# Performance work log

Hardware: AMD Instinct MI355X
Metric: run time of the kernel (lower is better)

## Reference

```python
"""Hybrid bidirectional encoder trunk (DEPTH interleaved layers) applied to two request
groups with the same weights.

Layer i uses token mixer (i mod 2): 0 -> windowed grouped-query attention (+-128 tokens,
per-head sink logit), 1 -> LongNet-style dilated attention with head groups
(window, dilation) = (128,1), (512,4), (2048,16), combined by softmax denominators.
Every layer: x += mixer(rmsnorm(x)); x += swiglu(rmsnorm(x)).
Both mixers use QK-norm and a shared T5 relative-position bias table.

Inputs : x_prompt (BATCH, SEQ, D_MODEL), x_sample (DEC_BATCH, DEC_SEQ, D_MODEL), weights.
Outputs: (y_prompt (BATCH, SEQ, D_MODEL), y_sample (DEC_BATCH, DEC_SEQ, D_MODEL)).
"""
import math
import jax, jax.numpy as jnp
from jax import lax
import numpy as np

D_MODEL = 1024
BATCH = 16
SEQ = 2048
DEPTH = 2
DEC_BATCH = 8
DEC_SEQ = 8192

N_HEADS = 16
N_KV_HEADS = 4
HEAD_DIM = D_MODEL // N_HEADS
Q_WIDTH = N_HEADS * HEAD_DIM
KV_WIDTH = N_KV_HEADS * HEAD_DIM
QKV_WIDTH = Q_WIDTH + 2 * KV_WIDTH
A_HALF_WINDOW = 128
A_BLOCK = 128
DILATED_GROUPS = ((128, 1), (512, 4), (2048, 16))
B_BLOCK = 64
NUM_BUCKETS = 32
MAX_DISTANCE = 1024
D_FF = ((8 * D_MODEL // 3 + 255) // 256) * 256
N_A_LAYERS = (DEPTH + 1) // 2
N_B_LAYERS = DEPTH // 2
EPS = 1e-6
NEG = -1e30


def rms_norm(x, g):
    xf = x.astype(jnp.float32)
    y = xf * lax.rsqrt(jnp.mean(xf * xf, axis=-1, keepdims=True) + EPS)
    return (y * g.astype(jnp.float32)).astype(x.dtype)


def t5_buckets(rel):
    """Bidirectional T5 bucketing of integer offsets rel = key_pos - query_pos (numpy, static)."""
    nb = NUM_BUCKETS // 2
    max_exact = nb // 2
    n = np.abs(rel)
    large = max_exact + (np.log(np.maximum(n, 1) / max_exact)
                         / math.log(MAX_DISTANCE / max_exact) * (nb - max_exact)).astype(np.int32)
    large = np.minimum(large, nb - 1)
    return ((rel > 0).astype(np.int32) * nb + np.where(n < max_exact, n, large)).astype(np.int32)


def relative_bias(rel_table, blk, dil):
    """Bias (H, blk, 3*blk) for a query block against its 3-block key window; token offset = dil * step offset."""
    qi = np.arange(blk)[:, None]
    kj = np.arange(3 * blk)[None, :]
    buckets = t5_buckets(dil * (kj - blk - qi))
    return jnp.take(rel_table, jnp.asarray(buckets), axis=0).transpose(2, 0, 1).astype(jnp.float32)


def banded_attention(q, k, v, bias, blk, half_window, sink):
    """Windowed GQA |i-j| <= half_window, in banded blocks of blk queries vs 3*blk keys.
    q (N, L, H, Dh); k, v (N, L, G, Dh); bias (H, blk, 3blk); sink (H,) or None.
    Returns o (N, L, H, Dh) float32 and log softmax denominator lse (N, L, H) float32."""
    N, L, H, Dh = q.shape
    G = k.shape[2]
    R = H // G
    nb = -(-L // blk)
    pad = nb * blk - L
    qp = jnp.pad(q, ((0, 0), (0, pad), (0, 0), (0, 0)))
    kp = jnp.pad(k, ((0, 0), (blk, blk + pad), (0, 0), (0, 0)))
    vp = jnp.pad(v, ((0, 0), (blk, blk + pad), (0, 0), (0, 0)))
    rel = np.arange(3 * blk)[None, :] - blk - np.arange(blk)[:, None]
    band = jnp.asarray(np.abs(rel) <= half_window)
    bias_g = bias.reshape(G, R, blk, 3 * blk)
    scale = Dh ** -0.5

    def one_block(n):
        start = n * blk
        qb = lax.dynamic_slice_in_dim(qp, start, blk, axis=1).reshape(N, blk, G, R, Dh).astype(jnp.float32)
        kb = lax.dynamic_slice_in_dim(kp, start, 3 * blk, axis=1).astype(jnp.float32)
        vb = lax.dynamic_slice_in_dim(vp, start, 3 * blk, axis=1).astype(jnp.float32)
        kpos = start - blk + jnp.arange(3 * blk)
        valid = jnp.logical_and(band, ((kpos >= 0) & (kpos < L))[None, :])
        s = jnp.einsum('nqgrd,nkgd->ngrqk', qb, kb) * scale + bias_g
        s = jnp.where(valid, s, NEG)
        lse = jax.nn.logsumexp(s, axis=-1)
        if sink is not None:
            lse = jnp.logaddexp(lse, sink.astype(jnp.float32).reshape(G, R)[None, :, :, None])
        p = jnp.exp(s - lse[..., None])
        o = jnp.einsum('ngrqk,nkgd->nqgrd', p, vb).reshape(N, blk, H, Dh)
        return o, lse.transpose(0, 3, 1, 2).reshape(N, blk, H)

    o, lse = lax.map(one_block, jnp.arange(nb))
    o = jnp.moveaxis(o, 0, 1).reshape(N, nb * blk, H, Dh)[:, :L]
    lse = jnp.moveaxis(lse, 0, 1).reshape(N, nb * blk, H)[:, :L]
    return o, lse


def split_heads(qkv_g, Bn, S):
    q = qkv_g[..., :Q_WIDTH].reshape(Bn, S, N_HEADS, HEAD_DIM)
    k = qkv_g[..., Q_WIDTH:Q_WIDTH + KV_WIDTH].reshape(Bn, S, N_KV_HEADS, HEAD_DIM)
    v = qkv_g[..., Q_WIDTH + KV_WIDTH:].reshape(Bn, S, N_KV_HEADS, HEAD_DIM)
    return q, k, v


def mixer_windowed(h, w_qkv, q_gain, k_gain, sink, w_o, rel_table):
    Bn, S, _ = h.shape
    q, k, v = split_heads(h @ w_qkv, Bn, S)
    q = rms_norm(q, q_gain)
    k = rms_norm(k, k_gain)
    bias = relative_bias(rel_table, A_BLOCK, 1)
    o, _ = banded_attention(q, k, v, bias, A_BLOCK, A_HALF_WINDOW, sink)
    return o.astype(h.dtype).reshape(Bn, S, Q_WIDTH) @ w_o


def mixer_dilated(h, w_qkv, q_gain, k_gain, w_o, rel_table):
    Bn, S, _ = h.shape
    qkv = h @ w_qkv
    outs, lses = [], []
    for gi, (window, dil) in enumerate(DILATED_GROUPS):
        q, k, v = split_heads(qkv[..., gi * QKV_WIDTH:(gi + 1) * QKV_WIDTH], Bn, S)
        q = rms_norm(q, q_gain[gi])
        k = rms_norm(k, k_gain[gi])
        Ls = S // dil
        fold = lambda t: t.reshape(Bn, Ls, dil, t.shape[2], HEAD_DIM).swapaxes(1, 2).reshape(Bn * dil, Ls, t.shape[2], HEAD_DIM)
        bias = relative_bias(rel_table, B_BLOCK, dil)
        o, lse = banded_attention(fold(q), fold(k), fold(v), bias, B_BLOCK, window // (2 * dil), None)
        outs.append(o.reshape(Bn, dil, Ls, N_HEADS, HEAD_DIM).swapaxes(1, 2).reshape(Bn, S, N_HEADS, HEAD_DIM))
        lses.append(lse.reshape(Bn, dil, Ls, N_HEADS).swapaxes(1, 2).reshape(Bn, S, N_HEADS))
    wts = jax.nn.softmax(jnp.stack(lses), axis=0)
    o = jnp.einsum('gbsh,gbshd->bshd', wts, jnp.stack(outs))
    return o.astype(h.dtype).reshape(Bn, S, Q_WIDTH) @ w_o


def swiglu(h, w_gate_up, w_down):
    gu = h @ w_gate_up
    return (jax.nn.silu(gu[..., :D_FF]) * gu[..., D_FF:]) @ w_down


def trunk(x, rel_table, norm_attn, norm_ffn, a_w_qkv, a_q_gain, a_k_gain, a_sink, a_w_o,
          b_w_qkv, b_q_gain, b_k_gain, b_w_o, ffn_w_gate_up, ffn_w_down):
    for i in range(DEPTH):
        h = rms_norm(x, norm_attn[i])
        j = i // 2
        if i % 2 == 0:
            x = x + mixer_windowed(h, a_w_qkv[j], a_q_gain[j], a_k_gain[j], a_sink[j], a_w_o[j], rel_table)
        else:
            x = x + mixer_dilated(h, b_w_qkv[j], b_q_gain[j], b_k_gain[j], b_w_o[j], rel_table)
        x = x + swiglu(rms_norm(x, norm_ffn[i]), ffn_w_gate_up[i], ffn_w_down[i])
    return x


def setup_inputs(seed: int = 0) -> dict:
    key = jax.random.key(seed)
    ks = jax.random.split(key, 16)
    f32 = jnp.float32
    nrm = lambda k, shape, s: jax.random.normal(k, shape, f32) * s
    n_grp = len(DILATED_GROUPS)
    return {
        "x_prompt": nrm(ks[0], (BATCH, SEQ, D_MODEL), 1.0),
        "x_sample": nrm(ks[1], (DEC_BATCH, DEC_SEQ, D_MODEL), 1.0),
        "rel_table": nrm(ks[2], (NUM_BUCKETS, N_HEADS), 0.5),
        "norm_attn": 1.0 + nrm(ks[3], (DEPTH, D_MODEL), 0.02),
        "norm_ffn": 1.0 + nrm(ks[4], (DEPTH, D_MODEL), 0.02),
        "a_w_qkv": nrm(ks[5], (N_A_LAYERS, D_MODEL, QKV_WIDTH), D_MODEL ** -0.5),
        "a_q_gain": 1.0 + nrm(ks[6], (N_A_LAYERS, HEAD_DIM), 0.02),
        "a_k_gain": 1.0 + nrm(ks[7], (N_A_LAYERS, HEAD_DIM), 0.02),
        "a_sink": nrm(ks[8], (N_A_LAYERS, N_HEADS), 1.0),
        "a_w_o": nrm(ks[9], (N_A_LAYERS, Q_WIDTH, D_MODEL), Q_WIDTH ** -0.5),
        "b_w_qkv": nrm(ks[10], (N_B_LAYERS, D_MODEL, n_grp * QKV_WIDTH), D_MODEL ** -0.5),
        "b_q_gain": 1.0 + nrm(ks[11], (N_B_LAYERS, n_grp, HEAD_DIM), 0.02),
        "b_k_gain": 1.0 + nrm(ks[12], (N_B_LAYERS, n_grp, HEAD_DIM), 0.02),
        "b_w_o": nrm(ks[13], (N_B_LAYERS, Q_WIDTH, D_MODEL), Q_WIDTH ** -0.5),
        "ffn_w_gate_up": nrm(ks[14], (DEPTH, D_MODEL, 2 * D_FF), D_MODEL ** -0.5),
        "ffn_w_down": nrm(ks[15], (DEPTH, D_FF, D_MODEL), D_FF ** -0.5),
    }


def reference(x_prompt, x_sample, rel_table, norm_attn, norm_ffn, a_w_qkv, a_q_gain, a_k_gain,
              a_sink, a_w_o, b_w_qkv, b_q_gain, b_k_gain, b_w_o, ffn_w_gate_up, ffn_w_down):
    y_prompt = trunk(x_prompt, rel_table, norm_attn, norm_ffn, a_w_qkv, a_q_gain, a_k_gain, a_sink, a_w_o,
                     b_w_qkv, b_q_gain, b_k_gain, b_w_o, ffn_w_gate_up, ffn_w_down)
    y_sample = trunk(x_sample, rel_table, norm_attn, norm_ffn, a_w_qkv, a_q_gain, a_k_gain, a_sink, a_w_o,
                     b_w_qkv, b_q_gain, b_k_gain, b_w_o, ffn_w_gate_up, ffn_w_down)
    return (y_prompt, y_sample)
```

## Files before the change

kernel.hip:

```cpp
#include <hip/hip_runtime.h>
#include <hip/hip_cooperative_groups.h>
#include <cstdio>
#include <cstdint>
namespace cg = cooperative_groups;
namespace pg8 {
#define PG8_LAS __attribute__((address_space(3)))
typedef unsigned short bf16_t;
typedef short bf16x8 __attribute__((ext_vector_type(8)));
typedef float f32x4 __attribute__((ext_vector_type(4)));
typedef unsigned u32x4 __attribute__((ext_vector_type(4)));
constexpr int BM = 256, BK = 64, HALF = 128, HTB = HALF * BK * 2  , STAGE_BYTES = 8 * HTB, NXCD = 8, WGM = 8;

__host__ __device__ __forceinline__ int lds_byte(int r, int c) { const int st = (r >> 4) * 2 + (c >> 5), rr = r & 15, cc = c & 31, ob = rr * 64 + cc * 2; return st * 1024 + (ob ^ (((ob >> 9) & 1) << 5)); }
__host__ __device__ __forceinline__ void stage_rc(int b, int& R, int& C) { const int st = b / 1024, sb = b % 1024, swz = sb ^ (((sb >> 9) & 1) << 5); R = (st >> 1) * 16 + swz / 64; C = (st & 1) * 32 + (swz % 64) / 2; }
__host__ __device__ __forceinline__ int perm32(int rho) { const int n = rho >> 4, i = rho & 15; return 8 * (i >> 2) + 4 * n + (i & 3); }

struct Unit { int pm, pn; };
struct Gemm { const bf16_t* A; const bf16_t* Bt; int M, N, K; };

struct StaticOrder {
    int nM, nN, nwg, G, c;
    __host__ __device__ void init(int M, int N, int G_, int c_) { nM = M / BM; nN = N / BM; nwg = nM * nN; G = G_; c = c_; }
    __host__ __device__ bool next(int i, Unit& u) const {
        const long L = (long)i * G + c; if (L >= nwg) return false;
        int wgid = (int)L; { const int q = nwg / NXCD, r = nwg % NXCD, xcd = wgid % NXCD, off = wgid / NXCD; wgid = (xcd < r ? xcd * (q + 1) : r * (q + 1) + (xcd - r) * q) + off; }
        const int nig = WGM * nN, gid = wgid / nig, fm = gid * WGM, gsz = (nM - fm) < WGM ? (nM - fm) : WGM;
        u.pm = fm + ((wgid % nig) % gsz); u.pn = (wgid % nig) / gsz; return true;
    }
    __device__ __forceinline__ void a_ready(const Unit&) const {}
    __device__ __forceinline__ void done(const Unit&) const {}
};

typedef __bf16 bf16x2_hw __attribute__((ext_vector_type(2)));
typedef float f32x2_hw __attribute__((ext_vector_type(2)));
__device__ __forceinline__ unsigned cvt_pk_bf16(float lo, float hi) { f32x2_hw v = {lo, hi}; bf16x2_hw b = __builtin_convertvector(v, bf16x2_hw); return __builtin_bit_cast(unsigned, b); }

struct EpiBf16 {
    static constexpr bool PERM = true, AFTER_DRAIN = false;
    bf16_t* O; int ldc;
    __device__ __forceinline__ void operator()(const f32x4 (&acc)[2][2][4][2], const Unit& u, int wr, int wc, int fr, int fq) const {
        const int row0 = u.pm * BM + wr * 64 + fr; const int col0 = u.pn * BM + wc * 32 + 8 * fq;
#pragma unroll
        for (int ai = 0; ai < 2; ++ai)
#pragma unroll
            for (int m = 0; m < 4; ++m) { bf16_t* rowp = O + (size_t)(row0 + ai * HALF + m * 16) * ldc + col0;
#pragma unroll
                for (int bj = 0; bj < 2; ++bj) { const f32x4 v0 = acc[ai][bj][m][0], v1 = acc[ai][bj][m][1];
                    u32x4 w; w.x = cvt_pk_bf16(v0[0], v0[1]); w.y = cvt_pk_bf16(v0[2], v0[3]); w.z = cvt_pk_bf16(v1[0], v1[1]); w.w = cvt_pk_bf16(v1[2], v1[3]);
                    *(u32x4*)(rowp + bj * HALF) = w; } }
    }
};
struct EpiSwiglu {
    static constexpr bool PERM = true, AFTER_DRAIN = false;
    bf16_t* O; int ldc;
    __device__ __forceinline__ static float act(float g, float up) { return g * up * __builtin_amdgcn_rcpf(1.0f + __builtin_amdgcn_exp2f(-1.44269504089f * g)); }
    __device__ __forceinline__ void operator()(const f32x4 (&acc)[2][2][4][2], const Unit& u, int wr, int wc, int fr, int fq) const {
        const int row0 = u.pm * BM + wr * 64 + fr; const int col0 = u.pn * HALF + wc * 32 + 8 * fq;
#pragma unroll
        for (int ai = 0; ai < 2; ++ai)
#pragma unroll
            for (int m = 0; m < 4; ++m) { bf16_t* rowp = O + (size_t)(row0 + ai * HALF + m * 16) * ldc + col0;
                const f32x4 g0 = acc[ai][0][m][0], g1 = acc[ai][0][m][1], u0 = acc[ai][1][m][0], u1 = acc[ai][1][m][1];
                u32x4 w; w.x = cvt_pk_bf16(act(g0[0], u0[0]), act(g0[1], u0[1])); w.y = cvt_pk_bf16(act(g0[2], u0[2]), act(g0[3], u0[3]));
                w.z = cvt_pk_bf16(act(g1[0], u1[0]), act(g1[1], u1[1])); w.w = cvt_pk_bf16(act(g1[2], u1[2]), act(g1[3], u1[3]));
                *(u32x4*)rowp = w; }
    }
};
struct EpiResid {
    static constexpr bool PERM = true, AFTER_DRAIN = false;
    const float* base0; const float* base1; int split; float* out; int ldc;
    __device__ __forceinline__ void operator()(const f32x4 (&acc)[2][2][4][2], const Unit& u, int wr, int wc, int fr, int fq) const {
        const int row0 = u.pm * BM + wr * 64 + fr; const int col0 = u.pn * BM + wc * 32 + 8 * fq;
        const float* bb = (u.pm * BM < split) ? base0 : base1 - (size_t)split * ldc;
#pragma unroll
        for (int ai = 0; ai < 2; ++ai)
#pragma unroll
            for (int m = 0; m < 4; ++m) { const size_t off = (size_t)(row0 + ai * HALF + m * 16) * ldc + col0;
#pragma unroll
// ... 102 lines not shown
            for (int b = 0; b < 2; ++b)
#pragma unroll
                for (int m = 0; m < 4; ++m)
#pragma unroll
                    for (int n = 0; n < 2; ++n) acc[a][b][m][n] = (f32x4){0.f, 0.f, 0.f, 0.f};
        cur = nxt; cA = nA; cB = nB; ++ui;
        if constexpr (ALIGN_EPI) { if (wr == 1) PG8_BAR; }
    }
    PG8_WAIT_V(0);
    if constexpr (!ALIGN_EPI) { if (wr == 0) PG8_BAR; }
    PG8_BAR;
    if constexpr (Epi::AFTER_DRAIN) { E.fused(acc, cur, wr, wc, fr, fq, lds, wid, lane); S.done(cur); }
#undef PG8_SA
#undef PG8_SB
#undef PG8_STAGE
#undef PG8_LDA
#undef PG8_LDB
#undef PG8_MMA
#undef PG8_WAIT_V
#undef PG8_WAIT_L
#undef PG8_BAR
#undef PG8_SCHED
}
}

constexpr int NWAVES = 8;
constexpr int D = 1024, DFF = 2816, NQKV = 1536;
constexpr int ROWS_P = 16 * 2048, ROWS_S = 8 * 8192, M = ROWS_P + ROWS_S;
constexpr float EPS = 1e-6f, LOG2E = 1.44269504089f;
#ifndef MK_SINGLE
#define MK_SINGLE 1
#endif
constexpr int NPHASES = 18;

constexpr size_t MiB = 1u << 20;
constexpr size_t WS_WQKVA = 2 * MiB;
constexpr size_t WS_WOA   = 5 * MiB;
constexpr size_t WS_WQKVB = 7 * MiB;
constexpr size_t WS_WOB   = 16 * MiB;
constexpr size_t WS_WGU   = 18 * MiB;
constexpr size_t WS_WDN   = 40 * MiB;
constexpr size_t WS_H     = 64 * MiB;
constexpr size_t WS_QKV   = 256 * MiB;
constexpr size_t WS_O0    = 544 * MiB;
constexpr size_t WS_O1    = 736 * MiB;
constexpr size_t WS_LSE   = 928 * MiB;
constexpr size_t WS_ACT   = 256 * MiB;
constexpr size_t WS_END   = 944 * MiB;
static_assert(WS_ACT + (size_t)M * DFF * 2 <= WS_LSE && WS_LSE + (size_t)2 * M * 16 * 4 <= WS_END, "ws map");

constexpr int LDS_BYTES = 147456;

#define LAS __attribute__((address_space(3)))
typedef unsigned short bf16;
typedef float f32x4 __attribute__((ext_vector_type(4)));
typedef float f32x16 __attribute__((ext_vector_type(16)));
typedef short bf16x8 __attribute__((ext_vector_type(8)));
typedef short s16x4 __attribute__((ext_vector_type(4)));
typedef unsigned u32x4 __attribute__((ext_vector_type(4)));
typedef unsigned u32x2 __attribute__((ext_vector_type(2)));
using pg8::cvt_pk_bf16;
__device__ __forceinline__ float bf2f(short s) { return __builtin_bit_cast(float, (unsigned)(unsigned short)s << 16); }
__device__ __forceinline__ float wave_sum(float v) {
#pragma unroll
    for (int o = 1; o < 64; o <<= 1) v += __shfl_xor(v, o);
    return v;
// ... 16 lines not shown
    LAS float* scr = (LAS float*)(lds + wave * 16384);
    unsigned char* ws = a.ws;
    constexpr int I_QA = 16 * 48, I_O = 16 * 32, I_QB = 16 * 144, I_GU = 16 * 176, I_DN = 44 * 32;
    constexpr int NITEMS = I_QA + I_O + I_QB + I_O + 2 * I_GU + 2 * I_DN;
    for (int it = gw; it < NITEMS; it += NGW) {
        int r = it;
        if (r < I_QA) { transpose_item(a.in[5], D, NQKV, (bf16*)(ws + WS_WQKVA), 64 * (r / 48), 32 * (r % 48), 32 * (r % 48), scr, lane); continue; } r -= I_QA;
        if (r < I_O)  { transpose_item(a.in[9], D, D, (bf16*)(ws + WS_WOA), 64 * (r / 32), 32 * (r % 32), 32 * (r % 32), scr, lane); continue; } r -= I_O;
        if (r < I_QB) { transpose_item(a.in[10], D, 3 * NQKV, (bf16*)(ws + WS_WQKVB), 64 * (r / 144), 32 * (r % 144), 32 * (r % 144), scr, lane); continue; } r -= I_QB;
        if (r < I_O)  { transpose_item(a.in[13], D, D, (bf16*)(ws + WS_WOB), 64 * (r / 32), 32 * (r % 32), 32 * (r % 32), scr, lane); continue; } r -= I_O;
        if (r < 2 * I_GU) { const int l = r / I_GU; r -= l * I_GU; const int n0 = 32 * (r % 176); const int f = n0 < DFF ? n0 : n0 - DFF;
            const int drow = 256 * (f / 128) + (n0 < DFF ? 0 : 128) + (f % 128);
            transpose_item(a.in[14] + (size_t)l * D * 2 * DFF, D, 2 * DFF, (bf16*)(ws + WS_WGU) + (size_t)l * 2 * DFF * D, 64 * (r / 176), n0, drow, scr, lane); continue; } r -= 2 * I_GU;
        { const int l = r / I_DN; r -= l * I_DN;
            transpose_item(a.in[15] + (size_t)l * DFF * D, DFF, D, (bf16*)(ws + WS_WDN) + (size_t)l * D * DFF, 64 * (r / 32), 32 * (r % 32), 32 * (r % 32), scr, lane); }
    }
}
__device__ __forceinline__ void norm_phase(const float* x0, const float* x1, const float* g, bf16* H, int gw, int NGW, int lane) {
    f32x4 gv[4];
#pragma unroll
    for (int j = 0; j < 4; ++j) gv[j] = *(const f32x4*)(g + 4 * lane + 256 * j);
    for (int m = gw; m < M; m += NGW) {
        const float* xr = (m < ROWS_P) ? x0 + (size_t)m * D : x1 + (size_t)(m - ROWS_P) * D;
        f32x4 v[4]; float s = 0.f;
#pragma unroll
        for (int j = 0; j < 4; ++j) { v[j] = *(const f32x4*)(xr + 4 * lane + 256 * j); s += (v[j].x * v[j].x + v[j].y * v[j].y) + (v[j].z * v[j].z + v[j].w * v[j].w); }
        const float rstd = 1.0f / sqrtf(wave_sum(s) * (1.0f / D) + EPS);
        bf16* orow = H + (size_t)m * D + 4 * lane;
#pragma unroll
        for (int j = 0; j < 4; ++j) { const f32x4 t = v[j] * rstd * gv[j]; u32x2 o; o.x = cvt_pk_bf16(t.x, t.y); o.y = cvt_pk_bf16(t.z, t.w); *(u32x2*)(orow + 256 * j) = o; }
    }
}

template <int HW, int MODE>
__device__ __forceinline__ void attn_phase(LAS unsigned char* lds, const bf16* __restrict__ QKV, bf16* O, const bf16* P1, float* LSEw, const float* LSE0, const float* LSE1,
                                           int dsh, const float* gq, const float* gk, const float* sink, const float* rel_table, int G, int bid, const int tid) {
    constexpr int NK = 64 + 2 * HW, KST = 144, VST = NK * 2 + 8, TBN = 2 * HW + 64, NPASS = NK / 64;
    constexpr int KS_OFF = 0, VT_OFF = NK * KST, TB_OFF = VT_OFF + 64 * VST;
    static_assert(TB_OFF + 4 * TBN * 4 <= 131072, "attention LDS");
    const int lane = tid & 63, w = __builtin_amdgcn_readfirstlane(tid >> 6), hh = w >> 1, half = w & 1;
    const int ql = lane & 31, g2 = lane >> 5;
    const int skk = tid >> 3, sdc = tid & 7;
    float gkr[8];
#pragma unroll
    for (int i = 0; i < 8; ++i) gkr[i] = gk[sdc * 8 + i];
    LAS float* Tb = (LAS float*)(lds + TB_OFF);
    constexpr int NU = (16 * 32 + 8 * 128) * 4;
    for (int u = bid; u < NU; u += G) {
        const int kvh = u & 3, tile = u >> 2;
        int seq_row0, lsh, tin;
        if (tile < 512) { seq_row0 = (tile >> 5) * 2048; lsh = 11; tin = tile & 31; }
        else { const int t2 = tile - 512; seq_row0 = ROWS_P + (t2 >> 7) * 8192; lsh = 13; tin = t2 & 127; }
        const int Ls = 1 << (lsh - dsh), tsh = lsh - dsh - 6;
        const int r = tin >> tsh, t0 = (tin & ((1 << tsh) - 1)) * 64;
        const bf16* base = QKV + (size_t)(seq_row0 + r) * NQKV;
        bf16x8 kraw[NPASS], vraw[NPASS];
#pragma unroll
        for (int p = 0; p < NPASS; ++p) {
            const int t = t0 - HW + p * 64 + skk;
            kraw[p] = (bf16x8){0, 0, 0, 0, 0, 0, 0, 0}; vraw[p] = kraw[p];
            if (t >= 0 && t < Ls) { const bf16* rp = base + ((size_t)t << dsh) * NQKV + D + kvh * 64 + sdc * 8; kraw[p] = *(const bf16x8*)rp; vraw[p] = *(const bf16x8*)(rp + 256); }
        }
        const int h = kvh * 4 + hh;
        const int rowq = seq_row0 + r + ((t0 + 32 * half + ql) << dsh);
        bf16x8 qf[4];
        {
            const bf16* qp = QKV + (size_t)rowq * NQKV + h * 64 + 8 * g2;
            bf16x8 qr[4]; float ss = 0.f;
#pragma unroll
            for (int ks = 0; ks < 4; ++ks) { qr[ks] = *(const bf16x8*)(qp + 16 * ks);
#pragma unroll
                for (int j = 0; j < 8; ++j) { const float f = bf2f(qr[ks][j]); ss += f * f; } }
            ss += __shfl_xor(ss, 32);
            const float rs = (1.0f / sqrtf(ss * (1.0f / 64.0f) + EPS)) * (0.125f * LOG2E);
#pragma unroll
            for (int ks = 0; ks < 4; ++ks) { const float* gp = gq + 16 * ks + 8 * g2; u32x4 pk;
                pk.x = cvt_pk_bf16(bf2f(qr[ks][0]) * rs * gp[0], bf2f(qr[ks][1]) * rs * gp[1]); pk.y = cvt_pk_bf16(bf2f(qr[ks][2]) * rs * gp[2], bf2f(qr[ks][3]) * rs * gp[3]);
                pk.z = cvt_pk_bf16(bf2f(qr[ks][4]) * rs * gp[4], bf2f(qr[ks][5]) * rs * gp[5]); pk.w = cvt_pk_bf16(bf2f(qr[ks][6]) * rs * gp[6], bf2f(qr[ks][7]) * rs * gp[7]);
                qf[ks] = __builtin_bit_cast(bf16x8, pk); }
        }
        for (int e = tid; e < 4 * TBN; e += NWAVES * 64) {
            const int hq = e / TBN, idx = e - hq * TBN, rel = idx - 31 - HW; float v = -1e30f;
            if (rel >= -HW && rel <= HW) { const int off = rel * (1 << dsh), n = off < 0 ? -off : off;
                int b = n < 8 ? n : (n < 15 ? 8 : n < 27 ? 9 : n < 50 ? 10 : n < 91 ? 11 : n < 166 ? 12 : n < 305 ? 13 : n < 559 ? 14 : 15);
                b += off > 0 ? 16 : 0; v = rel_table[b * 16 + kvh * 4 + hq] * LOG2E; }
            Tb[e] = v; }
#pragma unroll
        for (int p = 0; p < NPASS; ++p) {
            const int kk = p * 64 + skk; float f[8]; float ss = 0.f;
#pragma unroll
            for (int j = 0; j < 8; ++j) { f[j] = bf2f(kraw[p][j]); ss += f[j] * f[j]; }
            ss += __shfl_xor(ss, 1); ss += __shfl_xor(ss, 2); ss += __shfl_xor(ss, 4);
            const float rs = 1.0f / sqrtf(ss * (1.0f / 64.0f) + EPS);
            u32x4 pk; pk.x = cvt_pk_bf16(f[0] * rs * gkr[0], f[1] * rs * gkr[1]); pk.y = cvt_pk_bf16(f[2] * rs * gkr[2], f[3] * rs * gkr[3]);
            pk.z = cvt_pk_bf16(f[4] * rs * gkr[4], f[5] * rs * gkr[5]); pk.w = cvt_pk_bf16(f[6] * rs * gkr[6], f[7] * rs * gkr[7]);
            *(LAS u32x4*)(lds + KS_OFF + kk * KST + sdc * 16) = pk;
#pragma unroll
            for (int j = 0; j < 8; ++j) *(LAS short*)(lds + VT_OFF + (sdc * 8 + j) * VST + kk * 2) = vraw[p][j];
        }
        __syncthreads();
        f32x16 o0, o1;
#pragma unroll
        for (int i = 0; i < 16; ++i) { o0[i] = 0.f; o1[i] = 0.f; }
        float mrun = -1e30f, lsum = 0.f;
        for (int c = half; c <= half + HW / 16; ++c) {
            const int tb = t0 - HW + 32 * c;
            if (tb < 0 || tb >= Ls) continue;
            f32x16 s;
#pragma unroll
            for (int i = 0; i < 16; ++i) s[i] = 0.f;
#pragma unroll
            for (int ks = 0; ks < 4; ++ks) { const bf16x8 a = *(const LAS bf16x8*)(lds + KS_OFF + (32 * c + ql) * KST + (16 * ks + 8 * g2) * 2);
                s = __builtin_amdgcn_mfma_f32_32x32x16_bf16(a, qf[ks], s, 0, 0, 0); }
            const LAS float* tp = Tb + hh * TBN + 32 * (c - half) + 31 - ql + 4 * g2;
            float mx = -1e30f;
#pragma unroll
            for (int i = 0; i < 16; ++i) { s[i] += tp[8 * (i >> 2) + (i & 3)]; mx = fmaxf(mx, s[i]); }
            mx = fmaxf(mx, __shfl_xor(mx, 32));
            const float mn = fmaxf(mrun, mx), alpha = __builtin_amdgcn_exp2f(mrun - mn); mrun = mn;
            float rsum = 0.f;
#pragma unroll
            for (int i = 0; i < 16; ++i) { s[i] = __builtin_amdgcn_exp2f(s[i] - mn); rsum += s[i]; }
            lsum = lsum * alpha + rsum;
#pragma unroll
            for (int i = 0; i < 16; ++i) { o0[i] *= alpha; o1[i] *= alpha; }
            u32x4 pa, pb;
            pa.x = cvt_pk_bf16(s[0], s[1]); pa.y = cvt_pk_bf16(s[2], s[3]); pa.z = cvt_pk_bf16(s[4], s[5]); pa.w = cvt_pk_bf16(s[6], s[7]);
            pb.x = cvt_pk_bf16(s[8], s[9]); pb.y = cvt_pk_bf16(s[10], s[11]); pb.z = cvt_pk_bf16(s[12], s[13]); pb.w = cvt_pk_bf16(s[14], s[15]);
            const bf16x8 p0 = __builtin_bit_cast(bf16x8, pa), p1 = __builtin_bit_cast(bf16x8, pb);
            const LAS unsigned char* vp = lds + VT_OFF + ql * VST + (32 * c + 4 * g2) * 2;
#pragma unroll
            for (int mt = 0; mt < 2; ++mt) {
                const s16x4 a00 = *(const LAS s16x4*)(vp + mt * 32 * VST), a01 = *(const LAS s16x4*)(vp + mt * 32 * VST + 16);
                const s16x4 a10 = *(const LAS s16x4*)(vp + mt * 32 * VST + 32), a11 = *(const LAS s16x4*)(vp + mt * 32 * VST + 48);
                const bf16x8 v0 = __builtin_shufflevector(a00, a01, 0, 1, 2, 3, 4, 5, 6, 7), v1 = __builtin_shufflevector(a10, a11, 0, 1, 2, 3, 4, 5, 6, 7);
                if (mt == 0) { o0 = __builtin_amdgcn_mfma_f32_32x32x16_bf16(v0, p0, o0, 0, 0, 0); o0 = __builtin_amdgcn_mfma_f32_32x32x16_bf16(v1, p1, o0, 0, 0, 0); }
                else         { o1 = __builtin_amdgcn_mfma_f32_32x32x16_bf16(v0, p0, o1, 0, 0, 0); o1 = __builtin_amdgcn_mfma_f32_32x32x16_bf16(v1, p1, o1, 0, 0, 0); }
            }
        }
        lsum += __shfl_xor(lsum, 32);
        if (MODE == 0) lsum += __builtin_amdgcn_exp2f(sink[h] * LOG2E - mrun);
        float f0 = 0.f, f1 = 0.f, f2 = 1.0f / lsum;
        if (MODE == 1) { if (g2 == 0) LSEw[(size_t)rowq * 16 + h] = mrun + __builtin_amdgcn_logf(lsum); }
        if (MODE == 2) {
            const float l2 = mrun + __builtin_amdgcn_logf(lsum), l0 = LSE0[(size_t)rowq * 16 + h], l1 = LSE1[(size_t)rowq * 16 + h];
            const float mm = fmaxf(l2, fmaxf(l0, l1)), w0 = __builtin_amdgcn_exp2f(l0 - mm), w1 = __builtin_amdgcn_exp2f(l1 - mm), w2 = __builtin_amdgcn_exp2f(l2 - mm);
            const float iw = 1.0f / (w0 + w1 + w2); f0 = w0 * iw; f1 = w1 * iw; f2 = w2 * iw / lsum;
        }
        bf16* op = O + (size_t)rowq * D + h * 64 + 4 * g2;
        const bf16* pp = P1 + (size_t)rowq * D + h * 64 + 4 * g2;
#pragma unroll
        for (int mt = 0; mt < 2; ++mt)
#pragma unroll
            for (int q4 = 0; q4 < 4; ++q4) {
                float v[4];
#pragma unroll
                for (int j = 0; j < 4; ++j) v[j] = (mt == 0 ? o0[4 * q4 + j] : o1[4 * q4 + j]) * f2;
                if (MODE == 2) { const s16x4 a = *(const s16x4*)(op + mt * 32 + 8 * q4), b = *(const s16x4*)(pp + mt * 32 + 8 * q4);
#pragma unroll
                    for (int j = 0; j < 4; ++j) v[j] += f0 * bf2f(a[j]) + f1 * bf2f(b[j]); }
                u32x2 o; o.x = cvt_pk_bf16(v[0], v[1]); o.y = cvt_pk_bf16(v[2], v[3]);
                *(u32x2*)(op + mt * 32 + 8 * q4) = o;
            }
        __syncthreads();
    }
}

__global__ void __launch_bounds__(NWAVES * 64, 2) fwd_megakernel(Args a) {
    extern __shared__ __attribute__((aligned(16))) unsigned char lds_raw[];
    LAS unsigned char* lds = (LAS unsigned char*)lds_raw;
    cg::grid_group grid = cg::this_grid();
    const int G = gridDim.x, bid = blockIdx.x;
    unsigned char* ws = a.ws;
    bf16* H = (bf16*)(ws + WS_H); bf16* QKV = (bf16*)(ws + WS_QKV); bf16* O0 = (bf16*)(ws + WS_O0); bf16* O1 = (bf16*)(ws + WS_O1); bf16* ACT = (bf16*)(ws + WS_ACT);
    float* LSE0 = (float*)(ws + WS_LSE); float* LSE1 = LSE0 + (size_t)M * 16;
    const float* xin0 = a.in[0]; const float* xin1 = a.in[1]; float* out = a.out;

    for (int ph = a.ph_lo; ph < a.ph_hi; ++ph) {
        int tid = threadIdx.x; asm volatile("" : "+v"(tid));
        const int lane = tid & 63, wave = __builtin_amdgcn_readfirstlane(tid >> 6), gw = bid * NWAVES + wave, NGW = G * NWAVES;
        if (ph == 0) { prologue_weights(a, lds, gw, NGW, wave, lane); norm_phase(xin0, xin1, a.in[3], H, gw, NGW, lane); }
        else if (ph == 4 || ph == 7 || ph == 15) {
            const float* g = ph == 4 ? a.in[4] : ph == 7 ? a.in[3] + D : a.in[4] + D;
            norm_phase(out, out + (size_t)ROWS_P * D, g, H, gw, NGW, lane);
        }
        else if (ph == 1 || ph == 8 || ph == 10 || ph == 12) {
            const bf16* Bt = ph == 1 ? (const bf16*)(ws + WS_WQKVA) : (const bf16*)(ws + WS_WQKVB) + (size_t)((ph - 8) >> 1) * NQKV * D;
            pg8::Gemm g{H, Bt, M, NQKV, D}; pg8::StaticOrder S; S.init(M, NQKV, G, bid);
            pg8::EpiBf16 E{QKV, NQKV};
            pg8::gemm_phase<pg8::EpiBf16, pg8::StaticOrder, true, true>(lds, g, S, E, tid);
        }
        else if (ph == 2) attn_phase<128, 0>(lds, QKV, O0, nullptr, nullptr, nullptr, nullptr, 0, a.in[6], a.in[7], a.in[8], a.in[2], G, bid, tid);
        else if (ph == 9 || ph == 11) {
            const int gi = (ph - 9) >> 1;
            attn_phase<64, 1>(lds, QKV, gi ? O1 : O0, nullptr, gi ? LSE1 : LSE0, nullptr, nullptr, 2 * gi, a.in[11] + 64 * gi, a.in[12] + 64 * gi, nullptr, a.in[2], G, bid, tid);
        }
        else if (ph == 13) attn_phase<64, 2>(lds, QKV, O0, O1, nullptr, LSE0, LSE1, 4, a.in[11] + 128, a.in[12] + 128, nullptr, a.in[2], G, bid, tid);
        else if (ph == 3 || ph == 14 || ph == 6 || ph == 17) {
            const bool isdown = (ph == 6 || ph == 17);
            const bf16* A = isdown ? ACT : O0;
            const bf16* Bt = ph == 3 ? (const bf16*)(ws + WS_WOA) : ph == 14 ? (const bf16*)(ws + WS_WOB) : (const bf16*)(ws + WS_WDN) + (size_t)(ph == 17 ? 1 : 0) * D * DFF;
            pg8::Gemm g{A, Bt, M, D, isdown ? DFF : D}; pg8::StaticOrder S; S.init(M, D, G, bid);
            pg8::EpiResid E{ph == 3 ? xin0 : out, ph == 3 ? xin1 : out + (size_t)ROWS_P * D, ROWS_P, out, D};
            pg8::gemm_phase<pg8::EpiResid, pg8::StaticOrder, true, true>(lds, g, S, E, tid);
        }
        else {
            const bf16* Bt = (const bf16*)(ws + WS_WGU) + (size_t)(ph == 16 ? 1 : 0) * 2 * DFF * D;
            pg8::Gemm g{H, Bt, M, 2 * DFF, D}; pg8::StaticOrder S; S.init(M, 2 * DFF, G, bid);
            pg8::EpiSwiglu E{ACT, DFF};
            pg8::gemm_phase<pg8::EpiSwiglu, pg8::StaticOrder, true, true>(lds, g, S, E, tid);
        }
        if (ph + 1 < a.ph_hi) grid.sync();
    }
}

extern "C" void kernel_launch(void* const* d_in, const int* in_sizes, int n_in, void* d_out, int out_size, void* d_ws, size_t ws_size, hipStream_t stream) {
    static int grid = 0;
    if (grid == 0) {
        if (n_in != 16 || out_size != M * D || ws_size < WS_END) { fprintf(stderr, "kernel_launch: unexpected shapes (n_in %d out %d ws %zu)\n", n_in, out_size, ws_size); grid = -1; return; }
        int dev = 0, cus = 0, per_cu = 0;
        hipGetDevice(&dev); hipDeviceGetAttribute(&cus, hipDeviceAttributeMultiprocessorCount, dev);
        if (hipFuncSetAttribute((const void*)fwd_megakernel, hipFuncAttributeMaxDynamicSharedMemorySize, LDS_BYTES) != hipSuccess) { fprintf(stderr, "kernel_launch: hipFuncSetAttribute failed\n"); grid = -1; return; }
        hipOccupancyMaxActiveBlocksPerMultiprocessor(&per_cu, (const void*)fwd_megakernel, NWAVES * 64, LDS_BYTES);
        if (per_cu < 1) { fprintf(stderr, "kernel_launch: occupancy query says %d blocks/CU\n", per_cu); per_cu = 1; }
        (void)hipGetLastError();
        grid = cus;
    }
    if (grid < 0) return;
    Args a{};
    for (int i = 0; i < 16; ++i) a.in[i] = (const float*)d_in[i];
    a.out = (float*)d_out; a.ws = (unsigned char*)d_ws;
#if MK_SINGLE
    a.ph_lo = 0; a.ph_hi = NPHASES;
    void* kargs[] = {&a};
    hipError_t e = hipLaunchCooperativeKernel((const void*)fwd_megakernel, dim3(grid), dim3(NWAVES * 64), kargs, LDS_BYTES, stream);
    if (e != hipSuccess) fprintf(stderr, "kernel_launch: cooperative launch failed: %s (grid %d)\n", hipGetErrorString(e), grid);
#else
    for (int ph = 0; ph < NPHASES; ++ph) { a.ph_lo = ph; a.ph_hi = ph + 1; hipLaunchKernelGGL(fwd_megakernel, dim3(grid), dim3(NWAVES * 64), LDS_BYTES, stream, a); }
#endif
}
```

Measured before the change: 6.949 ms.

## Restructure attention: dilated row layout, static-max softmax, prefetched loads, XCD-aware scheduling

```diff
diff --git a/kernel.hip b/kernel.hip
--- a/kernel.hip
+++ b/kernel.hip
@@ -37,13 +37,16 @@
 
 struct EpiBf16 {
     static constexpr bool PERM = true, AFTER_DRAIN = false;
-    bf16_t* O; int ldc;
+    bf16_t* O; int ldc; int dsh; int split;
     __device__ __forceinline__ void operator()(const f32x4 (&acc)[2][2][4][2], const Unit& u, int wr, int wc, int fr, int fq) const {
         const int row0 = u.pm * BM + wr * 64 + fr; const int col0 = u.pn * BM + wc * 32 + 8 * fq;
+        const int lsh = (u.pm * BM < split) ? 11 : 13, lmask = (1 << lsh) - 1;
 #pragma unroll
         for (int ai = 0; ai < 2; ++ai)
 #pragma unroll
-            for (int m = 0; m < 4; ++m) { bf16_t* rowp = O + (size_t)(row0 + ai * HALF + m * 16) * ldc + col0;
+            for (int m = 0; m < 4; ++m) { const int row = row0 + ai * HALF + m * 16, rs = row - split, pos = rs & lmask;
+                const int orow = dsh ? (row - pos) + ((pos & ((1 << dsh) - 1)) << (lsh - dsh)) + (pos >> dsh) : row;
+                bf16_t* rowp = O + (size_t)orow * ldc + col0;
 #pragma unroll
                 for (int bj = 0; bj < 2; ++bj) { const f32x4 v0 = acc[ai][bj][m][0], v1 = acc[ai][bj][m][1];
                     u32x4 w; w.x = cvt_pk_bf16(v0[0], v0[1]); w.y = cvt_pk_bf16(v0[2], v0[3]); w.z = cvt_pk_bf16(v1[0], v1[1]); w.w = cvt_pk_bf16(v1[2], v1[3]);
@@ -212,6 +215,15 @@
 #define MK_SINGLE 1
 #endif
 constexpr int NPHASES = 18;
+#ifndef PROBE_DIAG
+#define PROBE_DIAG 0
+#endif
+#ifndef REPEAT_N
+#define REPEAT_N 4
+#endif
+#ifndef REPEAT_MASK
+#define REPEAT_MASK 0
+#endif
 
 constexpr size_t MiB = 1u << 20;
 constexpr size_t WS_WQKVA = 2 * MiB;
@@ -294,12 +306,27 @@
     }
 }
 
-template <int HW, int MODE>
+__device__ __forceinline__ float xhalf_max(float m) { auto rr = __builtin_amdgcn_permlane32_swap(__builtin_bit_cast(unsigned, m), __builtin_bit_cast(unsigned, m), false, false); return fmaxf(__builtin_bit_cast(float, rr[0]), __builtin_bit_cast(float, rr[1])); }
+__device__ __forceinline__ float xhalf_sum(float m) { auto rr = __builtin_amdgcn_permlane32_swap(__builtin_bit_cast(unsigned, m), __builtin_bit_cast(unsigned, m), false, false); return __builtin_bit_cast(float, rr[0]) + __builtin_bit_cast(float, rr[1]); }
+struct AttU { int kvh, rowp, rown, Ls, t0; };
+__device__ __forceinline__ AttU att_decode(int kvh, int tile, int dsh) {
+    AttU a; a.kvh = kvh; int seq_row0, lsh, tin;
+    if (tile < 512) { seq_row0 = (tile >> 5) * 2048; lsh = 11; tin = tile & 31; }
+    else { const int t2 = tile - 512; seq_row0 = ROWS_P + (t2 >> 7) * 8192; lsh = 13; tin = t2 & 127; }
+    const int tsh = lsh - dsh - 6, r = tin >> tsh; a.Ls = 1 << (lsh - dsh); a.rown = seq_row0 + r; a.rowp = seq_row0 + r * a.Ls; a.t0 = (tin & ((1 << tsh) - 1)) * 64; return a;
+}
+__device__ __forceinline__ bool att_unit(int i, int G, int bid, int& kvh, int& tile) {
+    constexpr int NT = 16 * 32 + 8 * 128;
+    if (G == 256) { const int xcd = bid & 7; kvh = xcd & 3; tile = (2 * i + (xcd >> 2)) * 32 + (bid >> 3); return tile < NT; }
+    const int u = bid + i * G; kvh = u & 3; tile = u >> 2; return tile < NT;
+}
+template <int HW, int MODE, int DIAG = 0>
 __device__ __forceinline__ void attn_phase(LAS unsigned char* lds, const bf16* __restrict__ QKV, bf16* O, const bf16* P1, float* LSEw, const float* LSE0, const float* LSE1,
                                            int dsh, const float* gq, const float* gk, const float* sink, const float* rel_table, int G, int bid, const int tid) {
     constexpr int NK = 64 + 2 * HW, KST = 144, VST = NK * 2 + 8, TBN = 2 * HW + 64, NPASS = NK / 64;
-    constexpr int KS_OFF = 0, VT_OFF = NK * KST, TB_OFF = VT_OFF + 64 * VST;
-    static_assert(TB_OFF + 4 * TBN * 4 <= 131072, "attention LDS");
+    constexpr int NVIT = NK * 2, NVI = (NVIT + 511) / 512;
+    constexpr int KS_OFF = 0, VT_OFF = NK * KST, TB_OFF = VT_OFF + 64 * VST, GQ_OFF = TB_OFF + 16 * TBN * 4;
+    static_assert(GQ_OFF + 256 + 16 <= 131072, "attention LDS");
     const int lane = tid & 63, w = __builtin_amdgcn_readfirstlane(tid >> 6), hh = w >> 1, half = w & 1;
     const int ql = lane & 31, g2 = lane >> 5;
     const int skk = tid >> 3, sdc = tid & 7;
@@ -307,46 +334,47 @@
 #pragma unroll
     for (int i = 0; i < 8; ++i) gkr[i] = gk[sdc * 8 + i];
     LAS float* Tb = (LAS float*)(lds + TB_OFF);
-    constexpr int NU = (16 * 32 + 8 * 128) * 4;
-    for (int u = bid; u < NU; u += G) {
-        const int kvh = u & 3, tile = u >> 2;
-        int seq_row0, lsh, tin;
-        if (tile < 512) { seq_row0 = (tile >> 5) * 2048; lsh = 11; tin = tile & 31; }
-        else { const int t2 = tile - 512; seq_row0 = ROWS_P + (t2 >> 7) * 8192; lsh = 13; tin = t2 & 127; }
-        const int Ls = 1 << (lsh - dsh), tsh = lsh - dsh - 6;
-        const int r = tin >> tsh, t0 = (tin & ((1 << tsh) - 1)) * 64;
-        const bf16* base = QKV + (size_t)(seq_row0 + r) * NQKV;
-        bf16x8 kraw[NPASS], vraw[NPASS];
-#pragma unroll
-        for (int p = 0; p < NPASS; ++p) {
-            const int t = t0 - HW + p * 64 + skk;
-            kraw[p] = (bf16x8){0, 0, 0, 0, 0, 0, 0, 0}; vraw[p] = kraw[p];
-            if (t >= 0 && t < Ls) { const bf16* rp = base + ((size_t)t << dsh) * NQKV + D + kvh * 64 + sdc * 8; kraw[p] = *(const bf16x8*)rp; vraw[p] = *(const bf16x8*)(rp + 256); }
-        }
+    LAS float* Gq = (LAS float*)(lds + GQ_OFF);
+    LAS float* Sh = (LAS float*)(lds + GQ_OFF + 256);
+    if (tid < 64) Gq[tid] = gq[tid] * (0.125f * LOG2E);
+    int tb_kvh = -1;
+    bf16x8 kraw[NPASS], vraw[NVI][4], qr[4];
+#define ATT_LOADS(au) do { \
+        const bf16* base_ = QKV + (size_t)(au).rowp * NQKV; \
+          \
+        _Pragma("unroll") for (int p = 0; p < NPASS; ++p) { int t = (au).t0 - HW + p * 64 + skk; t = t < 0 ? 0 : (t >= (au).Ls ? (au).Ls - 1 : t); \
+            kraw[p] = *(const bf16x8*)(base_ + (size_t)t * NQKV + D + (au).kvh * 64 + sdc * 8); } \
+        _Pragma("unroll") for (int iv = 0; iv < NVI; ++iv) { const int it = tid + 512 * iv, kg = (it < NVIT ? it : tid) >> 3; \
+            _Pragma("unroll") for (int jj = 0; jj < 4; ++jj) { int t = (au).t0 - HW + 4 * kg + jj; t = t < 0 ? 0 : (t >= (au).Ls ? (au).Ls - 1 : t); \
+                vraw[iv][jj] = *(const bf16x8*)(base_ + (size_t)t * NQKV + D + 256 + (au).kvh * 64 + sdc * 8); } } \
+        { const bf16* qp_ = base_ + (size_t)((au).t0 + 32 * half + ql) * NQKV + ((au).kvh * 4 + hh) * 64 + 8 * g2; \
+            _Pragma("unroll") for (int ks = 0; ks < 4; ++ks) qr[ks] = *(const bf16x8*)(qp_ + 16 * ks); } \
+    } while (0)
+    int ui = 0, ukvh, utile;
+    bool have = att_unit(0, G, bid, ukvh, utile);
+    AttU cu = att_decode(have ? ukvh : 0, have ? utile : 0, dsh);
+    ATT_LOADS(cu);
+    for (; have; ++ui) {
+        const int kvh = cu.kvh, t0 = cu.t0, Ls = cu.Ls;
         const int h = kvh * 4 + hh;
-        const int rowq = seq_row0 + r + ((t0 + 32 * half + ql) << dsh);
-        bf16x8 qf[4];
-        {
-            const bf16* qp = QKV + (size_t)rowq * NQKV + h * 64 + 8 * g2;
-            bf16x8 qr[4]; float ss = 0.f;
-#pragma unroll
-            for (int ks = 0; ks < 4; ++ks) { qr[ks] = *(const bf16x8*)(qp + 16 * ks);
-#pragma unroll
-                for (int j = 0; j < 8; ++j) { const float f = bf2f(qr[ks][j]); ss += f * f; } }
-            ss += __shfl_xor(ss, 32);
-            const float rs = (1.0f / sqrtf(ss * (1.0f / 64.0f) + EPS)) * (0.125f * LOG2E);
-#pragma unroll
-            for (int ks = 0; ks < 4; ++ks) { const float* gp = gq + 16 * ks + 8 * g2; u32x4 pk;
-                pk.x = cvt_pk_bf16(bf2f(qr[ks][0]) * rs * gp[0], bf2f(qr[ks][1]) * rs * gp[1]); pk.y = cvt_pk_bf16(bf2f(qr[ks][2]) * rs * gp[2], bf2f(qr[ks][3]) * rs * gp[3]);
-                pk.z = cvt_pk_bf16(bf2f(qr[ks][4]) * rs * gp[4], bf2f(qr[ks][5]) * rs * gp[5]); pk.w = cvt_pk_bf16(bf2f(qr[ks][6]) * rs * gp[6], bf2f(qr[ks][7]) * rs * gp[7]);
-                qf[ks] = __builtin_bit_cast(bf16x8, pk); }
-        }
-        for (int e = tid; e < 4 * TBN; e += NWAVES * 64) {
-            const int hq = e / TBN, idx = e - hq * TBN, rel = idx - 31 - HW; float v = -1e30f;
-            if (rel >= -HW && rel <= HW) { const int off = rel * (1 << dsh), n = off < 0 ? -off : off;
-                int b = n < 8 ? n : (n < 15 ? 8 : n < 27 ? 9 : n < 50 ? 10 : n < 91 ? 11 : n < 166 ? 12 : n < 305 ? 13 : n < 559 ? 14 : 15);
-                b += off > 0 ? 16 : 0; v = rel_table[b * 16 + kvh * 4 + hq] * LOG2E; }
-            Tb[e] = v; }
+        const int rowq = cu.rown + ((t0 + 32 * half + ql) << dsh);
+        if (kvh != tb_kvh) {
+            float gqm = 0.f, gkm = 0.f;
+            for (int i = 0; i < 64; ++i) { gqm = fmaxf(gqm, fabsf(gq[i])); gkm = fmaxf(gkm, fabsf(gk[i])); }
+            float sh[4];
+#pragma unroll
+            for (int hq = 0; hq < 4; ++hq) { float bm = -1e30f; for (int b = 0; b < 32; ++b) bm = fmaxf(bm, rel_table[b * 16 + kvh * 4 + hq]); sh[hq] = (8.0f * gqm * gkm + bm) * LOG2E; }
+            if (tid < 4) Sh[tid] = tid == 0 ? sh[0] : tid == 1 ? sh[1] : tid == 2 ? sh[2] : sh[3];
+            for (int e = tid; e < 16 * TBN; e += NWAVES * 64) {
+                const int hq = e / (4 * TBN), b4 = (e / TBN) & 3, j = e % TBN, idx = j + 3 - b4, rel = idx - 31 - HW; float v = -1e30f;
+                if (rel >= -HW && rel <= HW) { const int off = rel * (1 << dsh), n = off < 0 ? -off : off;
+                    int b = n < 8 ? n : (n < 15 ? 8 : n < 27 ? 9 : n < 50 ? 10 : n < 91 ? 11 : n < 166 ? 12 : n < 305 ? 13 : n < 559 ? 14 : 15);
+                    b += off > 0 ? 16 : 0; v = rel_table[b * 16 + kvh * 4 + hq] * LOG2E - (hq == 0 ? sh[0] : hq == 1 ? sh[1] : hq == 2 ? sh[2] : sh[3]); }
+                Tb[e] = v; }
+            tb_kvh = kvh;
+        }
+        if (DIAG >= 3) { _Pragma("unroll") for (int p = 0; p < NPASS; ++p) asm volatile("" :: "v"(kraw[p])); _Pragma("unroll") for (int iv = 0; iv < NVI; ++iv) _Pragma("unroll") for (int jj = 0; jj < 4; ++jj) asm volatile("" :: "v"(vraw[iv][jj])); }
+        if (DIAG < 3)
 #pragma unroll
         for (int p = 0; p < NPASS; ++p) {
             const int kk = p * 64 + skk; float f[8]; float ss = 0.f;
@@ -357,53 +385,78 @@
             u32x4 pk; pk.x = cvt_pk_bf16(f[0] * rs * gkr[0], f[1] * rs * gkr[1]); pk.y = cvt_pk_bf16(f[2] * rs * gkr[2], f[3] * rs * gkr[3]);
             pk.z = cvt_pk_bf16(f[4] * rs * gkr[4], f[5] * rs * gkr[5]); pk.w = cvt_pk_bf16(f[6] * rs * gkr[6], f[7] * rs * gkr[7]);
             *(LAS u32x4*)(lds + KS_OFF + kk * KST + sdc * 16) = pk;
-#pragma unroll
-            for (int j = 0; j < 8; ++j) *(LAS short*)(lds + VT_OFF + (sdc * 8 + j) * VST + kk * 2) = vraw[p][j];
-        }
+        }
+        if (DIAG < 3)
+#pragma unroll
+        for (int iv = 0; iv < NVI; ++iv) { const int it = tid + 512 * iv, kg = it >> 3;
+            if (it < NVIT) {
+#pragma unroll
+                for (int j = 0; j < 8; ++j) { const s16x4 t4 = {vraw[iv][0][j], vraw[iv][1][j], vraw[iv][2][j], vraw[iv][3][j]};
+                    *(LAS s16x4*)(lds + VT_OFF + (sdc * 8 + j) * VST + kg * 8) = t4; } } }
         __syncthreads();
+        bf16x8 qf[4];
+        {
+            float ss = 0.f;
+#pragma unroll
+            for (int ks = 0; ks < 4; ++ks)
+#pragma unroll
+                for (int j = 0; j < 8; ++j) { const float f = bf2f(qr[ks][j]); ss += f * f; }
+            ss += __shfl_xor(ss, 32);
+            const float rs = 1.0f / sqrtf(ss * (1.0f / 64.0f) + EPS);
+#pragma unroll
+            for (int ks = 0; ks < 4; ++ks) { const f32x4 ga = *(const LAS f32x4*)(Gq + 16 * ks + 8 * g2), gb = *(const LAS f32x4*)(Gq + 16 * ks + 8 * g2 + 4); u32x4 pk;
+                pk.x = cvt_pk_bf16(bf2f(qr[ks][0]) * rs * ga[0], bf2f(qr[ks][1]) * rs * ga[1]); pk.y = cvt_pk_bf16(bf2f(qr[ks][2]) * rs * ga[2], bf2f(qr[ks][3]) * rs * ga[3]);
+                pk.z = cvt_pk_bf16(bf2f(qr[ks][4]) * rs * gb[0], bf2f(qr[ks][5]) * rs * gb[1]); pk.w = cvt_pk_bf16(bf2f(qr[ks][6]) * rs * gb[2], bf2f(qr[ks][7]) * rs * gb[3]);
+                qf[ks] = __builtin_bit_cast(bf16x8, pk); }
+        }
+        { int nk, nt; have = att_unit(ui + 1, G, bid, nk, nt); if (have) cu = att_decode(nk, nt, dsh); ATT_LOADS(cu); }
         f32x16 o0, o1;
 #pragma unroll
         for (int i = 0; i < 16; ++i) { o0[i] = 0.f; o1[i] = 0.f; }
-        float mrun = -1e30f, lsum = 0.f;
-        for (int c = half; c <= half + HW / 16; ++c) {
-            const int tb = t0 - HW + 32 * c;
-            if (tb < 0 || tb >= Ls) continue;
+        float lsum = 0.f; const float mrun = Sh[hh];
+        int c_lo = half, c_hi = half + HW / 16;
+        { const int lo2 = (HW - t0 + 31) >> 5, hi2 = ((Ls + HW - t0) >> 5) - 1; c_lo = lo2 > c_lo ? lo2 : c_lo; c_hi = hi2 < c_hi ? hi2 : c_hi; }
+        if (DIAG >= 2) c_hi = c_lo - 1;
+        const LAS unsigned char* kbase = lds + KS_OFF + ql * KST + 16 * g2;
+        const LAS float* tbase = Tb + (hh * 4 + (ql & 3)) * TBN + 28 - (ql & ~3) + 4 * g2 - 32 * half;
+        const LAS unsigned char* vbase = lds + VT_OFF + ql * VST + 8 * g2;
+        bf16x8 ka[4];
+#pragma unroll
+        for (int ks = 0; ks < 4; ++ks) ka[ks] = *(const LAS bf16x8*)(kbase + c_lo * 32 * KST + 32 * ks);
+        for (int c = c_lo; c <= c_hi; ++c) {
+            f32x4 bz[4]; s16x4 vf[2][4]; bf16x8 kn[4];
+#pragma unroll
+            for (int q4 = 0; q4 < 4; ++q4) bz[q4] = *(const LAS f32x4*)(tbase + 32 * c + 8 * q4);
+            const int cn = c < c_hi ? c + 1 : c;
+#pragma unroll
+            for (int ks = 0; ks < 4; ++ks) kn[ks] = *(const LAS bf16x8*)(kbase + cn * 32 * KST + 32 * ks);
+#pragma unroll
+            for (int mt = 0; mt < 2; ++mt)
+#pragma unroll
+                for (int j = 0; j < 4; ++j) vf[mt][j] = *(const LAS s16x4*)(vbase + mt * 32 * VST + c * 64 + 16 * j);
+            __builtin_amdgcn_sched_barrier(0);
             f32x16 s;
 #pragma unroll
             for (int i = 0; i < 16; ++i) s[i] = 0.f;
 #pragma unroll
-            for (int ks = 0; ks < 4; ++ks) { const bf16x8 a = *(const LAS bf16x8*)(lds + KS_OFF + (32 * c + ql) * KST + (16 * ks + 8 * g2) * 2);
-                s = __builtin_amdgcn_mfma_f32_32x32x16_bf16(a, qf[ks], s, 0, 0, 0); }
-            const LAS float* tp = Tb + hh * TBN + 32 * (c - half) + 31 - ql + 4 * g2;
-            float mx = -1e30f;
-#pragma unroll
-            for (int i = 0; i < 16; ++i) { s[i] += tp[8 * (i >> 2) + (i & 3)]; mx = fmaxf(mx, s[i]); }
-            mx = fmaxf(mx, __shfl_xor(mx, 32));
-            const float mn = fmaxf(mrun, mx), alpha = __builtin_amdgcn_exp2f(mrun - mn); mrun = mn;
-            float rsum = 0.f;
-#pragma unroll
-            for (int i = 0; i < 16; ++i) { s[i] = __builtin_amdgcn_exp2f(s[i] - mn); rsum += s[i]; }
-            lsum = lsum * alpha + rsum;
-#pragma unroll
-            for (int i = 0; i < 16; ++i) { o0[i] *= alpha; o1[i] *= alpha; }
+            for (int ks = 0; ks < 4; ++ks) s = __builtin_amdgcn_mfma_f32_32x32x16_bf16(ka[ks], qf[ks], s, 0, 0, 0);
+#pragma unroll
+            for (int i = 0; i < 16; ++i) { s[i] = __builtin_amdgcn_exp2f(s[i] + bz[i >> 2][i & 3]); lsum += s[i]; }
             u32x4 pa, pb;
             pa.x = cvt_pk_bf16(s[0], s[1]); pa.y = cvt_pk_bf16(s[2], s[3]); pa.z = cvt_pk_bf16(s[4], s[5]); pa.w = cvt_pk_bf16(s[6], s[7]);
             pb.x = cvt_pk_bf16(s[8], s[9]); pb.y = cvt_pk_bf16(s[10], s[11]); pb.z = cvt_pk_bf16(s[12], s[13]); pb.w = cvt_pk_bf16(s[14], s[15]);
             const bf16x8 p0 = __builtin_bit_cast(bf16x8, pa), p1 = __builtin_bit_cast(bf16x8, pb);
-            const LAS unsigned char* vp = lds + VT_OFF + ql * VST + (32 * c + 4 * g2) * 2;
-#pragma unroll
-            for (int mt = 0; mt < 2; ++mt) {
-                const s16x4 a00 = *(const LAS s16x4*)(vp + mt * 32 * VST), a01 = *(const LAS s16x4*)(vp + mt * 32 * VST + 16);
-                const s16x4 a10 = *(const LAS s16x4*)(vp + mt * 32 * VST + 32), a11 = *(const LAS s16x4*)(vp + mt * 32 * VST + 48);
-                const bf16x8 v0 = __builtin_shufflevector(a00, a01, 0, 1, 2, 3, 4, 5, 6, 7), v1 = __builtin_shufflevector(a10, a11, 0, 1, 2, 3, 4, 5, 6, 7);
-                if (mt == 0) { o0 = __builtin_amdgcn_mfma_f32_32x32x16_bf16(v0, p0, o0, 0, 0, 0); o0 = __builtin_amdgcn_mfma_f32_32x32x16_bf16(v1, p1, o0, 0, 0, 0); }
-                else         { o1 = __builtin_amdgcn_mfma_f32_32x32x16_bf16(v0, p0, o1, 0, 0, 0); o1 = __builtin_amdgcn_mfma_f32_32x32x16_bf16(v1, p1, o1, 0, 0, 0); }
-            }
+            o0 = __builtin_amdgcn_mfma_f32_32x32x16_bf16(__builtin_shufflevector(vf[0][0], vf[0][1], 0, 1, 2, 3, 4, 5, 6, 7), p0, o0, 0, 0, 0);
+            o1 = __builtin_amdgcn_mfma_f32_32x32x16_bf16(__builtin_shufflevector(vf[1][0], vf[1][1], 0, 1, 2, 3, 4, 5, 6, 7), p0, o1, 0, 0, 0);
+            o0 = __builtin_amdgcn_mfma_f32_32x32x16_bf16(__builtin_shufflevector(vf[0][2], vf[0][3], 0, 1, 2, 3, 4, 5, 6, 7), p1, o0, 0, 0, 0);
+            o1 = __builtin_amdgcn_mfma_f32_32x32x16_bf16(__builtin_shufflevector(vf[1][2], vf[1][3], 0, 1, 2, 3, 4, 5, 6, 7), p1, o1, 0, 0, 0);
+#pragma unroll
+            for (int ks = 0; ks < 4; ++ks) ka[ks] = kn[ks];
         }
         lsum += __shfl_xor(lsum, 32);
         if (MODE == 0) lsum += __builtin_amdgcn_exp2f(sink[h] * LOG2E - mrun);
         float f0 = 0.f, f1 = 0.f, f2 = 1.0f / lsum;
-        if (MODE == 1) { if (g2 == 0) LSEw[(size_t)rowq * 16 + h] = mrun + __builtin_amdgcn_logf(lsum); }
+        if (MODE == 1 && DIAG == 0) { if (g2 == 0) LSEw[(size_t)rowq * 16 + h] = mrun + __builtin_amdgcn_logf(lsum); }
         if (MODE == 2) {
             const float l2 = mrun + __builtin_amdgcn_logf(lsum), l0 = LSE0[(size_t)rowq * 16 + h], l1 = LSE1[(size_t)rowq * 16 + h];
             const float mm = fmaxf(l2, fmaxf(l0, l1)), w0 = __builtin_amdgcn_exp2f(l0 - mm), w1 = __builtin_amdgcn_exp2f(l1 - mm), w2 = __builtin_amdgcn_exp2f(l2 - mm);
@@ -422,11 +475,13 @@
 #pragma unroll
                     for (int j = 0; j < 4; ++j) v[j] += f0 * bf2f(a[j]) + f1 * bf2f(b[j]); }
                 u32x2 o; o.x = cvt_pk_bf16(v[0], v[1]); o.y = cvt_pk_bf16(v[2], v[3]);
-                *(u32x2*)(op + mt * 32 + 8 * q4) = o;
+                if (DIAG == 0) *(u32x2*)(op + mt * 32 + 8 * q4) = o; else asm volatile("" :: "v"(o));
             }
         __syncthreads();
     }
-}
+#undef ATT_LOADS
+}
+
 
 __global__ void __launch_bounds__(NWAVES * 64, 2) fwd_megakernel(Args a) {
     extern __shared__ __attribute__((aligned(16))) unsigned char lds_raw[];
@@ -438,7 +493,7 @@
     float* LSE0 = (float*)(ws + WS_LSE); float* LSE1 = LSE0 + (size_t)M * 16;
     const float* xin0 = a.in[0]; const float* xin1 = a.in[1]; float* out = a.out;
 
-    for (int ph = a.ph_lo; ph < a.ph_hi; ++ph) {
+    for (int ph = a.ph_lo, rep = 0; ph < a.ph_hi;) {
         int tid = threadIdx.x; asm volatile("" : "+v"(tid));
         const int lane = tid & 63, wave = __builtin_amdgcn_readfirstlane(tid >> 6), gw = bid * NWAVES + wave, NGW = G * NWAVES;
         if (ph == 0) { prologue_weights(a, lds, gw, NGW, wave, lane); norm_phase(xin0, xin1, a.in[3], H, gw, NGW, lane); }
@@ -449,12 +504,15 @@
         else if (ph == 1 || ph == 8 || ph == 10 || ph == 12) {
             const bf16* Bt = ph == 1 ? (const bf16*)(ws + WS_WQKVA) : (const bf16*)(ws + WS_WQKVB) + (size_t)((ph - 8) >> 1) * NQKV * D;
             pg8::Gemm g{H, Bt, M, NQKV, D}; pg8::StaticOrder S; S.init(M, NQKV, G, bid);
-            pg8::EpiBf16 E{QKV, NQKV};
+            pg8::EpiBf16 E{QKV, NQKV, ph == 10 ? 2 : ph == 12 ? 4 : 0, ROWS_P};
             pg8::gemm_phase<pg8::EpiBf16, pg8::StaticOrder, true, true>(lds, g, S, E, tid);
         }
         else if (ph == 2) attn_phase<128, 0>(lds, QKV, O0, nullptr, nullptr, nullptr, nullptr, 0, a.in[6], a.in[7], a.in[8], a.in[2], G, bid, tid);
         else if (ph == 9 || ph == 11) {
             const int gi = (ph - 9) >> 1;
+#if PROBE_DIAG
+            if (rep >= 1) attn_phase<64, 1, PROBE_DIAG>(lds, QKV, gi ? O1 : O0, nullptr, gi ? LSE1 : LSE0, nullptr, nullptr, 2 * gi, a.in[11] + 64 * gi, a.in[12] + 64 * gi, nullptr, a.in[2], G, bid, tid); else
+#endif
             attn_phase<64, 1>(lds, QKV, gi ? O1 : O0, nullptr, gi ? LSE1 : LSE0, nullptr, nullptr, 2 * gi, a.in[11] + 64 * gi, a.in[12] + 64 * gi, nullptr, a.in[2], G, bid, tid);
         }
         else if (ph == 13) attn_phase<64, 2>(lds, QKV, O0, O1, nullptr, LSE0, LSE1, 4, a.in[11] + 128, a.in[12] + 128, nullptr, a.in[2], G, bid, tid);
@@ -472,7 +530,9 @@
             pg8::EpiSwiglu E{ACT, DFF};
             pg8::gemm_phase<pg8::EpiSwiglu, pg8::StaticOrder, true, true>(lds, g, S, E, tid);
         }
-        if (ph + 1 < a.ph_hi) grid.sync();
+        const bool again = ((REPEAT_MASK >> ph) & 1) && rep < REPEAT_N;
+        if (ph + 1 < a.ph_hi || again) grid.sync();
+        if (again) ++rep; else { rep = 0; ++ph; }
     }
 }
 
```

Result: faster. 6.663 ms (-4.1%).
